# Optimization experiments

Measured on AMD Instinct MI355X. Metric: run time of the kernel, lower is better.

## Reference

```python
import math
import jax, jax.numpy as jnp
from jax import lax
import numpy as np

D_MODEL = 1024
BATCH = 2
SEQ = 8192
DEPTH = 4

D_MIX = 2 * D_MODEL
D_BRANCH = D_MIX // 4
CONV_W = 4
EPS = 1e-6

LRU_HEADS = 8
LRU_HDIM = D_BRANCH // LRU_HEADS
LRU_C = 8.0
S5_GROUP = 16
S5_GROUPS = D_BRANCH // S5_GROUP
S5_STATE = 64
GLA_HEADS = 4
GLA_DK = D_BRANCH // 2
GLA_HK = GLA_DK // GLA_HEADS
GLA_HV = D_BRANCH // GLA_HEADS
GLA_RANK = 16
GLA_TAU = 16.0
GLA_CHUNK = 64
SSD_HDIM = 64
SSD_HEADS = D_BRANCH // SSD_HDIM
SSD_GROUPS = 2
SSD_HPG = SSD_HEADS // SSD_GROUPS
SSD_STATE = 128
SSD_CHUNK = 64
SSD_CONV_DIM = D_BRANCH + 2 * SSD_GROUPS * SSD_STATE

IN_SIZES = (
    D_BRANCH, D_BRANCH,
    D_BRANCH, D_BRANCH,
    GLA_DK, GLA_DK, D_BRANCH, D_BRANCH, GLA_RANK,
    D_BRANCH, SSD_CONV_DIM, SSD_HEADS,
)
D_IN = sum(IN_SIZES)


F32 = jnp.float32


def rmsnorm(x, w):
    xf = x.astype(F32)
    y = xf * lax.rsqrt(jnp.mean(xf * xf, axis=-1, keepdims=True) + EPS)
    return (y * w.astype(F32)).astype(x.dtype)


def causal_dwconv(x, w, b):
    c = x.shape[-1]
    y = lax.conv_general_dilated(x, w[:, None, :].astype(x.dtype), window_strides=(1,),
                                 padding=[(CONV_W - 1, 0)],
                                 dimension_numbers=("NWC", "WIO", "NWC"),
                                 feature_group_count=c)
    return y + b.astype(x.dtype)


def _linear_combine(e1, e2):
    a1, b1 = e1
    a2, b2 = e2
    return a1 * a2, a2 * b1 + b2


def _complex_linear_combine(e1, e2):
    a1r, a1i, b1r, b1i = e1
    a2r, a2i, b2r, b2i = e2
    return (a2r * a1r - a2i * a1i, a2r * a1i + a2i * a1r,
            a2r * b1r - a2i * b1i + b2r, a2r * b1i + a2i * b1r + b2i)


def rglru_mixer(xa, za, conv_w, conv_b, w_r, b_r, w_i, b_i, lru_l):
    bsz, s, _ = xa.shape
    u = causal_dwconv(xa, conv_w, conv_b).astype(F32)
    uh = u.reshape(bsz, s, LRU_HEADS, LRU_HDIM)
    r = jax.nn.sigmoid(jnp.einsum("bshi,hij->bshj", uh, w_r.astype(F32)).reshape(bsz, s, D_BRANCH) + b_r.astype(F32))
    i = jax.nn.sigmoid(jnp.einsum("bshi,hij->bshj", uh, w_i.astype(F32)).reshape(bsz, s, D_BRANCH) + b_i.astype(F32))
    log_a = -LRU_C * r * jax.nn.softplus(-lru_l.astype(F32))
    a = jnp.exp(log_a)
    mult = jnp.sqrt(-jnp.expm1(2.0 * log_a))
    _, h = lax.associative_scan(_linear_combine, (a, mult * i * u), axis=1)
    return h * jax.nn.silu(za.astype(F32))


def s5_mixer(ub, zb, lam_re, lam_im, log_dt, b_re, b_im, c_re, c_im, d_skip, glu_w, glu_b):
    bsz, s, _ = ub.shape
    u = ub.astype(F32)
    ug = u.reshape(bsz, s, S5_GROUPS, S5_GROUP)
    lr = lam_re.astype(F32)
    li = lam_im.astype(F32)
    dt = jnp.exp(log_dt.astype(F32))[:, None]
    mag = jnp.exp(lr * dt)
    ab_re = mag * jnp.cos(li * dt)
    ab_im = mag * jnp.sin(li * dt)
    den = lr * lr + li * li
    nr = ab_re - 1.0
    coef_re = (nr * lr + ab_im * li) / den
    coef_im = (ab_im * lr - nr * li) / den
    br = b_re.astype(F32)
    bi = b_im.astype(F32)
    bb_re = coef_re[..., None] * br - coef_im[..., None] * bi
    bb_im = coef_re[..., None] * bi + coef_im[..., None] * br
    bu_re = jnp.einsum("bsgp,gnp->bsgn", ug, bb_re)
    bu_im = jnp.einsum("bsgp,gnp->bsgn", ug, bb_im)
    a_re = jnp.broadcast_to(ab_re, bu_re.shape)
    a_im = jnp.broadcast_to(ab_im, bu_re.shape)
    _, _, st_re, st_im = lax.associative_scan(_complex_linear_combine, (a_re, a_im, bu_re, bu_im), axis=1)
    y = (jnp.einsum("bsgn,gpn->bsgp", st_re, c_re.astype(F32))
         - jnp.einsum("bsgn,gpn->bsgp", st_im, c_im.astype(F32)))
    y = y.reshape(bsz, s, D_BRANCH) + d_skip.astype(F32) * u
    y = jax.nn.gelu(y)
    y = y * jax.nn.sigmoid(y @ glu_w.astype(F32) + glu_b.astype(F32))
    return y * jax.nn.silu(zb.astype(F32))


def gla_mixer(q, k, v, zc, g_low, w_gate, b_gate, norm_w):
    bsz, s, _ = q.shape
    nc = s // GLA_CHUNK
    shp = (bsz, nc, GLA_CHUNK, GLA_HEADS, -1)
    q = q.astype(F32).reshape(shp) * (GLA_HK ** -0.5)
    k = k.astype(F32).reshape(shp)
    v = v.astype(F32).reshape(shp)
    logits = g_low.astype(F32) @ w_gate.astype(F32) + b_gate.astype(F32)
    g = (jax.nn.log_sigmoid(logits) / GLA_TAU).reshape(shp)
    gc = jnp.cumsum(g, axis=2)
    g_last = gc[:, :, -1:]
    q_dec = q * jnp.exp(gc)
    k_inv = k * jnp.exp(-gc)
    k_end = k * jnp.exp(g_last - gc)
    mask = jnp.tril(jnp.ones((GLA_CHUNK, GLA_CHUNK), dtype=bool))
    scores = jnp.where(mask, jnp.einsum("bnihd,bnjhd->bnhij", q_dec, k_inv), 0.0)
    o_intra = jnp.einsum("bnhij,bnjhe->bnihe", scores, v)
    chunk_kv = jnp.einsum("bnjhd,bnjhe->bnhde", k_end, v)
    decay = jnp.exp(g_last[:, :, 0])

    def step(state, inp):
        dec, kv = inp
        return dec[..., None] * state + kv, state

    init = jnp.zeros((bsz, GLA_HEADS, GLA_HK, GLA_HV), F32)
    _, prev = lax.scan(step, init, (jnp.moveaxis(decay, 1, 0), jnp.moveaxis(chunk_kv, 1, 0)))
    prev = jnp.moveaxis(prev, 0, 1)
    o = o_intra + jnp.einsum("bnihd,bnhde->bnihe", q_dec, prev)
    o = o * lax.rsqrt(jnp.mean(o * o, axis=-1, keepdims=True) + EPS) * norm_w.astype(F32)
    o = o.reshape(bsz, s, D_BRANCH)
    return o * jax.nn.silu(zc.astype(F32))


def ssd_mixer(zd, xbc, dt_raw, conv_w, conv_b, dt_bias, a_log, d_skip, norm_w):
    bsz, s, _ = zd.shape
    nc = s // SSD_CHUNK
    xbc = jax.nn.silu(causal_dwconv(xbc, conv_w, conv_b).astype(F32))
    xs, bm, cm = jnp.split(xbc, [D_BRANCH, D_BRANCH + SSD_GROUPS * SSD_STATE], axis=-1)
    x = xs.reshape(bsz, nc, SSD_CHUNK, SSD_GROUPS, SSD_HPG, SSD_HDIM)
    bm = bm.reshape(bsz, nc, SSD_CHUNK, SSD_GROUPS, SSD_STATE)
    cm = cm.reshape(bsz, nc, SSD_CHUNK, SSD_GROUPS, SSD_STATE)
    dt = jax.nn.softplus(dt_raw.astype(F32) + dt_bias.astype(F32))
    a = -jnp.exp(a_log.astype(F32))
    dt_t = jnp.moveaxis((dt).reshape(bsz, nc, SSD_CHUNK, SSD_GROUPS, SSD_HPG), 2, -1)
    a_cum = jnp.cumsum(jnp.moveaxis((dt * a).reshape(bsz, nc, SSD_CHUNK, SSD_GROUPS, SSD_HPG), 2, -1), axis=-1)
    mask = jnp.tril(jnp.ones((SSD_CHUNK, SSD_CHUNK), dtype=bool))
    diff = a_cum[..., :, None] - a_cum[..., None, :]
    seg = jnp.where(mask, jnp.exp(jnp.where(mask, diff, 0.0)), 0.0)
    cb = jnp.einsum("bnigs,bnjgs->bngij", cm, bm)
    m = cb[:, :, :, None] * seg * dt_t[..., None, :]
    y_diag = jnp.einsum("bnghij,bnjghp->bnighp", m, x)
    decay_end = jnp.exp(a_cum[..., -1:] - a_cum) * dt_t
    states = jnp.einsum("bnjgs,bnghj,bnjghp->bnghps", bm, decay_end, x)
    chunk_decay = jnp.exp(a_cum[..., -1])

    def step(state, inp):
        dec, st = inp
        return dec[..., None, None] * state + st, state

    init = jnp.zeros((bsz, SSD_GROUPS, SSD_HPG, SSD_HDIM, SSD_STATE), F32)
    _, prev = lax.scan(step, init, (jnp.moveaxis(chunk_decay, 1, 0), jnp.moveaxis(states, 1, 0)))
    prev = jnp.moveaxis(prev, 0, 1)
    y_off = jnp.einsum("bnigs,bnghps,bnghi->bnighp", cm, prev, jnp.exp(a_cum))
    y = y_diag + y_off + d_skip.astype(F32).reshape(SSD_GROUPS, SSD_HPG)[:, :, None] * x
    y = y.reshape(bsz, s, D_BRANCH) * jax.nn.silu(zd.astype(F32))
    y = y * lax.rsqrt(jnp.mean(y * y, axis=-1, keepdims=True) + EPS) * norm_w.astype(F32)
    return y


def setup_inputs(seed: int = 0) -> dict:
    key = jax.random.key(seed)
    ks = jax.random.split(key, 40)
    nrm = lambda k, shape, scale: jax.random.normal(k, shape, F32) * scale
    uni = lambda k, shape, lo, hi: jax.random.uniform(k, shape, F32, lo, hi)
    L = DEPTH
    x = jax.random.normal(ks[0], (BATCH, SEQ, D_MODEL), F32)
    norm_w = 1.0 + nrm(ks[1], (L, D_MODEL), 0.02)
    w_in = nrm(ks[2], (L, D_MODEL, D_IN), D_MODEL ** -0.5)
    lru_conv_w = nrm(ks[3], (L, CONV_W, D_BRANCH), CONV_W ** -0.5)
    lru_conv_b = nrm(ks[4], (L, D_BRANCH), 0.02)
    lru_w_r = nrm(ks[5], (L, LRU_HEADS, LRU_HDIM, LRU_HDIM), LRU_HDIM ** -0.5)
    lru_b_r = nrm(ks[6], (L, D_BRANCH), 0.02)
    lru_w_i = nrm(ks[7], (L, LRU_HEADS, LRU_HDIM, LRU_HDIM), LRU_HDIM ** -0.5)
    lru_b_i = nrm(ks[8], (L, D_BRANCH), 0.02)
    p = uni(ks[9], (L, D_BRANCH), 0.9, 0.999) ** (1.0 / LRU_C)
    lru_l = jnp.log(p) - jnp.log1p(-p)
    n_idx = jnp.arange(S5_STATE, dtype=F32)
    s5_lam_re = -0.5 + nrm(ks[10], (L, S5_GROUPS, S5_STATE), 0.01)
    s5_lam_im = math.pi * n_idx + nrm(ks[11], (L, S5_GROUPS, S5_STATE), 0.01)
    s5_log_dt = uni(ks[12], (L, S5_GROUPS), math.log(1e-3), math.log(1e-1))
    s5_b_re = nrm(ks[13], (L, S5_GROUPS, S5_STATE, S5_GROUP), (2.0 * S5_GROUP) ** -0.5)
    s5_b_im = nrm(ks[14], (L, S5_GROUPS, S5_STATE, S5_GROUP), (2.0 * S5_GROUP) ** -0.5)
    s5_c_re = nrm(ks[15], (L, S5_GROUPS, S5_GROUP, S5_STATE), (2.0 * S5_STATE) ** -0.5)
    s5_c_im = nrm(ks[16], (L, S5_GROUPS, S5_GROUP, S5_STATE), (2.0 * S5_STATE) ** -0.5)
    s5_d = nrm(ks[17], (L, D_BRANCH), 1.0)
    s5_glu_w = nrm(ks[18], (L, D_BRANCH, D_BRANCH), D_BRANCH ** -0.5)
    s5_glu_b = nrm(ks[19], (L, D_BRANCH), 0.02)
    gla_w_gate = nrm(ks[20], (L, GLA_RANK, GLA_DK), GLA_RANK ** -0.5)
    gla_b_gate = nrm(ks[21], (L, GLA_DK), 0.1)
    gla_norm_w = 1.0 + nrm(ks[22], (L, GLA_HV), 0.02)
    ssd_conv_w = nrm(ks[23], (L, CONV_W, SSD_CONV_DIM), CONV_W ** -0.5)
    ssd_conv_b = nrm(ks[24], (L, SSD_CONV_DIM), 0.02)
    dt0 = jnp.exp(uni(ks[25], (L, SSD_HEADS), math.log(1e-3), math.log(1e-1)))
    ssd_dt_bias = dt0 + jnp.log(-jnp.expm1(-dt0))
    ssd_a_log = jnp.log(uni(ks[26], (L, SSD_HEADS), 1.0, 16.0))
    ssd_d = 1.0 + nrm(ks[27], (L, SSD_HEADS), 0.1)
    ssd_norm_w = 1.0 + nrm(ks[28], (L, D_BRANCH), 0.02)
# ... rest of the reference not shown
```

## Files before the change

kernel.hip:

```cpp
#include <hip/hip_runtime.h>
#include <hip/hip_cooperative_groups.h>
#include <cstdio>
#include <cstdint>
namespace cg = cooperative_groups;

#ifndef DBG_MASK
#define DBG_MASK 0xFFF
#endif
#ifndef PROBE_DUP
#define PROBE_DUP 0
#endif
#ifndef PROBE_MIX
#define PROBE_MIX 0
#endif
#ifndef MK_PER_PHASE
#define MK_PER_PHASE 0
#endif

namespace pg8 {
#define PG8_LAS __attribute__((address_space(3)))
typedef unsigned short bf16_t;
typedef short bf16x8 __attribute__((ext_vector_type(8)));
typedef float f32x4 __attribute__((ext_vector_type(4)));
typedef unsigned u32x4 __attribute__((ext_vector_type(4)));
// ... 332 lines not shown
    LAS f32x2* P = (LAS f32x2*)lds;
    LAS f32x2* BL = P + 32 * 64;
    LAS f32x2* CL = BL + 64 * 16;
    unsigned char* tb = a.ws + WS_S5T + (size_t)l * S5T_LAYER;
    const float dt = expf(a.in[I_SLDT][l * 32 + g]);
    const float* LR = a.in[I_SLR] + l * 2048 + g * 64; const float* LI = a.in[I_SLI] + l * 2048 + g * 64;
    for (int idx = tid; idx < 2048; idx += NTHR) { const int dd = idx >> 6, n = idx & 63, d = dh * 32 + dd;
        const float m = expf(LR[n] * dt * (float)d), ang = LI[n] * dt * (float)d; const f32x2 v = {m * cosf(ang), m * sinf(ang)}; P[dd * 64 + n] = v;
        if (dh == 0 && d <= 16) ((f32x2*)(tb + S5T_PW))[(g * 64 + n) * 17 + d] = v;
        if (dh == 0 && d == 1) ((f32x2*)(tb + S5T_AB))[g * 64 + n] = v; }
    for (int idx = tid; idx < 1024; idx += NTHR) { const int n = idx >> 4, q = idx & 15; const float lr = LR[n], li = LI[n];
        const float mag = expf(lr * dt), abr = mag * cosf(li * dt), abi = mag * sinf(li * dt), den = lr * lr + li * li, nr = abr - 1.0f;
        const float cr = (nr * lr + abi * li) / den, ci = (abi * lr - nr * li) / den;
        const float br = a.in[I_SBR][((size_t)(l * 32 + g) * 64 + n) * 16 + q], bi = a.in[I_SBI][((size_t)(l * 32 + g) * 64 + n) * 16 + q];
        const f32x2 v = {cr * br - ci * bi, cr * bi + ci * br}; BL[n * 16 + q] = v;
        if (dh == 0) { bf16* BC = (bf16*)(tb + S5T_BC); BC[(g * 128 + n) * 16 + q] = (bf16)f2bf(v.x); BC[(g * 128 + 64 + n) * 16 + q] = (bf16)f2bf(v.y); } }
    for (int idx = tid; idx < 1024; idx += NTHR) { const int p = idx >> 6, n = idx & 63;
        const f32x2 v = {a.in[I_SCR][((size_t)(l * 32 + g) * 16 + p) * 64 + n], a.in[I_SCI][((size_t)(l * 32 + g) * 16 + p) * 64 + n]}; CL[p * 64 + n] = v;
        if (dh == 0) { bf16* CC = (bf16*)(tb + S5T_CC); CC[(g * 16 + p) * 128 + 2 * n] = (bf16)f2bf(v.x); CC[(g * 16 + p) * 128 + 2 * n + 1] = (bf16)f2bf(-v.y); } }
    if (dh == 0 && tid < 64) { const float m64 = expf(64.0f * LR[tid] * dt), ang = 64.0f * LI[tid] * dt; const f32x2 v = {m64 * cosf(ang), m64 * sinf(ang)}; ((f32x2*)(tb + S5T_A64))[g * 64 + tid] = v; }
    __syncthreads();
    { const int pq = tid & 255, p = pq >> 4, q = pq & 15, dq = tid >> 8; float s[16];
#pragma unroll
      for (int i = 0; i < 16; ++i) s[i] = 0.f;
#pragma unroll 1
      for (int nh = 0; nh < 4; ++nh) { float cbr[16], cbi[16];
#pragma unroll
          for (int n = 0; n < 16; ++n) { const f32x2 cv = CL[p * 64 + nh * 16 + n], bv = BL[(nh * 16 + n) * 16 + q]; cbr[n] = cv.x * bv.x - cv.y * bv.y; cbi[n] = cv.x * bv.y + cv.y * bv.x; }
#pragma unroll
          for (int i = 0; i < 16; ++i) { const LAS f32x2* pp = P + (dq * 16 + i) * 64 + nh * 16; float t = 0.f;
#pragma unroll
              for (int n = 0; n < 16; ++n) { const f32x2 pw = pp[n]; t += cbr[n] * pw.x - cbi[n] * pw.y; }
              s[i] += t; } }
      bf16* KT = (bf16*)(tb + S5T_KT);
#pragma unroll
      for (int i = 0; i < 16; ++i) KT[((size_t)(g * 64 + dh * 32 + dq * 16 + i) * 16 + p) * 16 + q] = (bf16)f2bf(s[i]); }
    __syncthreads();
}

__device__ __forceinline__ void p0_prologue(const Args& a, LAS unsigned char* lds, int vcu, int G) {
    const int tid = opaque_tid(), lane = tid & 63, wave = __builtin_amdgcn_readfirstlane(tid >> 6);
    for (int item = vcu; item < DEPTH * 64; item += G) p0_s5_tables(a, lds, item);
    for (int idx = vcu * NTHR + tid; idx < DEPTH * 2 * 8 * 64 * 64; idx += G * NTHR) { const int i = idx & 63, j = (idx >> 6) & 63, h = (idx >> 12) & 7, gate = (idx >> 15) & 1, l = idx >> 16;
        ((bf16*)(a.ws + WS_LRW))[idx] = (bf16)f2bf(a.in[gate ? I_LWI : I_LWR][((size_t)(l * 8 + h) * 64 + i) * 64 + j]); }
    LAS float* scr = (LAS float*)(lds + wave * 16384);
    const int gw = vcu * NWAVES + wave, NGW = G * NWAVES;
    for (int it = gw; it < DEPTH * 128; it += NGW) { const int l = it >> 7;
        p0_transpose_item<false>(a.in[I_SGW] + (size_t)l * 512 * 512, 512, 512, 16, nullptr, (bf16*)(a.ws + WS_GLUT) + (size_t)l * 512 * 512, scr, it & 127, lane); }
    constexpr int I_IN = (DM / 64) * (NPAD / 32), I_OUT = (2048 / 64) * (DM / 32);
    for (int it = gw; it < DEPTH * (I_IN + I_OUT); it += NGW) {
        const int l = it / (I_IN + I_OUT); int r = it % (I_IN + I_OUT);
        if (r < I_IN) p0_transpose_item<true>(a.in[I_WIN] + (size_t)l * DM * DIN, DM, DIN, NPAD / 32, a.in[I_NORMW] + l * DM, (bf16*)(a.ws + WS_WIN) + (size_t)l * NPAD * DM, scr, r, lane);
        else p0_transpose_item<false>(a.in[I_WOUT] + (size_t)l * 2048 * DM, 2048, DM, DM / 32, nullptr, (bf16*)(a.ws + WS_WOUT) + (size_t)l * DM * 2048, scr, r - I_IN, lane);
    }
    float* rowss0 = (float*)(a.ws + WS_PART);
    for (int m0 = gw; m0 < T; m0 += 4 * NGW) {
        f32x4 v[4][4];
#pragma unroll
        for (int r = 0; r < 4; ++r)
#pragma unroll
            for (int j = 0; j < 4; ++j) v[r][j] = ((const GAS f32x4*)(a.in[I_X] + (size_t)(m0 + r * NGW) * DM) + lane)[64 * j];
        PIN_MEM();
#pragma unroll
        for (int r = 0; r < 4; ++r) { const int m = m0 + r * NGW; float s = 0.f;
            GAS unsigned long long* o8 = (GAS unsigned long long*)((bf16*)a.out + (size_t)m * DM) + lane;
#pragma unroll
            for (int j = 0; j < 4; ++j) { const f32x4 x = v[r][j]; s += (x.x * x.x + x.y * x.y) + (x.z * x.z + x.w * x.w);
                o8[64 * j] = (unsigned long long)pk2(x.x, x.y) | ((unsigned long long)pk2(x.z, x.w) << 32); }
            s = wave_sum(s); if (lane < 16) rowss0[(size_t)m * 16 + lane] = lane == 0 ? s : 0.f; }
    }
}

__device__ __forceinline__ void ex_chunk(const Args& a, int l, int c) {
    const int tid = opaque_tid(), lane = tid & 63, w = __builtin_amdgcn_readfirstlane(tid >> 6), l15 = lane & 15, lq = lane >> 4;
    const int nt = w & 1, tt = w >> 1, t = c * 64 + 16 * tt + l15;
    const bf16* wp = (const bf16*)(a.ws + WS_WIN) + ((size_t)l * NPAD + PJ + 16 * nt + l15) * DM + 8 * lq;
    const bf16* xp = (const bf16*)a.out + (size_t)t * DM + 8 * lq;
    const float* rs = (const float*)(a.ws + WS_PART) + (size_t)l * T * 16 + (size_t)t * 16;
    const f32x4 p0 = *(const GAS f32x4*)(rs), p1 = *(const GAS f32x4*)(rs + 4), p2 = *(const GAS f32x4*)(rs + 8), p3 = *(const GAS f32x4*)(rs + 12);
    f32x4 acc = (f32x4){0.f, 0.f, 0.f, 0.f};
#pragma unroll 1
    for (int kb = 0; kb < 4; ++kb) { bf16x8 xf[8], yf[8];
#pragma unroll
        for (int k8 = 0; k8 < 8; ++k8) { xf[k8] = *(const GAS bf16x8*)(wp + 32 * (kb * 8 + k8)); yf[k8] = *(const GAS bf16x8*)(xp + 32 * (kb * 8 + k8)); }
        PIN_MEM();
#pragma unroll
        for (int k8 = 0; k8 < 8; ++k8) acc = mfma32(xf[k8], yf[k8], acc); }
    const float rsum = (((p0[0] + p0[1]) + (p0[2] + p0[3])) + ((p1[0] + p1[1]) + (p1[2] + p1[3]))) + (((p2[0] + p2[1]) + (p2[2] + p2[3])) + ((p3[0] + p3[1]) + (p3[2] + p3[3])));
    const float rstd = frsq(rsum * (1.0f / 1024.0f) + EPS);
    *(GAS f32x4*)((float*)(a.ws + WS_EX) + (size_t)t * 32 + 16 * nt + 4 * lq) = acc * rstd;
}

template <int CTRL> __device__ __forceinline__ float dppf(float old, float v) { return __builtin_bit_cast(float, __builtin_amdgcn_update_dpp(__builtin_bit_cast(int, old), __builtin_bit_cast(int, v), CTRL, 0xF, 0xF, false)); }
#define LRU_SCAN_STEP(CTRL) do { const float Ap = dppf<CTRL>(1.0f, A[mt]), Bp = dppf<CTRL>(0.0f, B[mt]); B[mt] = A[mt] * Bp + B[mt]; A[mt] = A[mt] * Ap; } while (0)
__device__ __forceinline__ void lru_chunk(const Args& a, int l, int c, bool fin, LAS unsigned char* lds, bool dry = false, bool conv_only = false) {
    const int tid = opaque_tid(), lane = tid & 63, h = __builtin_amdgcn_readfirstlane(tid >> 6), l15 = lane & 15, lq = lane >> 4;
    const int t0 = c * 64; const bool hp = (c % CPB) != 0;
    bf16* PR = (bf16*)(a.ws + WS_PROJ);
    bf16x8 yf[4][2];
#pragma unroll
    for (int ks = 0; ks < 2; ++ks) {
        const int i0 = h * 64 + 32 * ks + 8 * lq; float cw[4][8], cb[8];
#pragma unroll
        for (int v = 0; v < 4; ++v) { const f32x4 w0 = *(const GAS f32x4*)(a.in[I_LCW] + (size_t)(l * 4 + v) * 512 + i0), w1 = *(const GAS f32x4*)(a.in[I_LCW] + (size_t)(l * 4 + v) * 512 + i0 + 4);
            cw[v][0] = w0[0]; cw[v][1] = w0[1]; cw[v][2] = w0[2]; cw[v][3] = w0[3]; cw[v][4] = w1[0]; cw[v][5] = w1[1]; cw[v][6] = w1[2]; cw[v][7] = w1[3]; }
        { const f32x4 b0 = *(const GAS f32x4*)(a.in[I_LCB] + l * 512 + i0), b1 = *(const GAS f32x4*)(a.in[I_LCB] + l * 512 + i0 + 4);
          cb[0] = b0[0]; cb[1] = b0[1]; cb[2] = b0[2]; cb[3] = b0[3]; cb[4] = b1[0]; cb[5] = b1[1]; cb[6] = b1[2]; cb[7] = b1[3]; }
#pragma unroll
        for (int mt = 0; mt < 4; ++mt) { const int t = 16 * mt + l15; float u[8];
#pragma unroll
            for (int q = 0; q < 8; ++q) u[q] = cb[q];
#pragma unroll
            for (int v = 0; v < 4; ++v) { const int tt = t - 3 + v; const int row = (t0 + tt) < 0 ? 0 : (t0 + tt);
                v4u raw = *(const GAS v4u*)(PR + (size_t)row * PJ + A_X + i0);
                if (!(tt >= 0 || hp)) raw = (v4u){0u, 0u, 0u, 0u};
                u[0] += cw[v][0] * bflo(raw.x); u[1] += cw[v][1] * bfhi(raw.x); u[2] += cw[v][2] * bflo(raw.y); u[3] += cw[v][3] * bfhi(raw.y);
                u[4] += cw[v][4] * bflo(raw.z); u[5] += cw[v][5] * bfhi(raw.z); u[6] += cw[v][6] * bflo(raw.w); u[7] += cw[v][7] * bfhi(raw.w); }
            v4u pk; pk.x = pk2(u[0], u[1]); pk.y = pk2(u[2], u[3]); pk.z = pk2(u[4], u[5]); pk.w = pk2(u[6], u[7]); yf[mt][ks] = __builtin_bit_cast(bf16x8, pk); }
    }
    if (conv_only) {
#pragma unroll
        for (int mt = 0; mt < 4; ++mt) { asm volatile("" :: "v"(yf[mt][0]), "v"(yf[mt][1])); }
        return; }
    const bf16* WRt = (const bf16*)(a.ws + WS_LRW) + (size_t)((l * 2 + 0) * 8 + h) * 4096; const bf16* WIt = (const bf16*)(a.ws + WS_LRW) + (size_t)((l * 2 + 1) * 8 + h) * 4096;
#define LRU_LOADS(J, XR, XI, BR, BI, LL) do { const int ch0_ = h * 64 + 16 * (J) + 4 * lq; \
        _Pragma("unroll") for (int ks = 0; ks < 2; ++ks) { XR[ks] = *(const GAS bf16x8*)(WRt + (size_t)(16 * (J) + l15) * 64 + 32 * ks + 8 * lq); XI[ks] = *(const GAS bf16x8*)(WIt + (size_t)(16 * (J) + l15) * 64 + 32 * ks + 8 * lq); } \
        BR = *(const GAS f32x4*)(a.in[I_LBR] + l * 512 + ch0_); BI = *(const GAS f32x4*)(a.in[I_LBI] + l * 512 + ch0_); LL = *(const GAS f32x4*)(a.in[I_LL] + l * 512 + ch0_); \
        } while (0)
    bf16x8 cxr[2], cxi[2], nxr[2], nxi[2]; f32x4 br4, bi4, ll4, nbr, nbi, nll;
    LRU_LOADS(0, cxr, cxi, br4, bi4, ll4);
#pragma unroll 1
    for (int jt = 0; jt < 4; ++jt) {
        const int jn = jt < 3 ? jt + 1 : 3;
        LRU_LOADS(jn, nxr, nxi, nbr, nbi, nll);
        const int ch0 = h * 64 + 16 * jt + 4 * lq;
        f32x4 hin4 = (f32x4){0.f, 0.f, 0.f, 0.f}; v2u czv[4];
#pragma unroll
        for (int mt = 0; mt < 4; ++mt) czv[mt] = (v2u){0u, 0u};
        if (fin) { hin4 = *(const GAS f32x4*)((const float*)(a.ws + WS_LRUH) + (size_t)c * 512 + ch0);
#pragma unroll
            for (int mt = 0; mt < 4; ++mt) czv[mt] = *(const GAS v2u*)(PR + (size_t)(t0 + 16 * mt + l15) * PJ + A_Z + ch0); }
        PIN_MEM();
        f32x4 ar[4], ai[4], au[4];
#pragma unroll
        for (int mt = 0; mt < 4; ++mt) { ar[mt] = (f32x4){0.f, 0.f, 0.f, 0.f}; ai[mt] = ar[mt]; au[mt] = ar[mt]; }
#pragma unroll
        for (int ks = 0; ks < 2; ++ks) {
            bf16x8 xu = (bf16x8){0, 0, 0, 0, 0, 0, 0, 0};
#pragma unroll
            for (int e = 0; e < 8; ++e) xu[e] = (32 * ks + 8 * lq + e == 16 * jt + l15) ? (short)0x3F80 : (short)0;
#pragma unroll
            for (int mt = 0; mt < 4; ++mt) { ar[mt] = mfma32(cxr[ks], yf[mt][ks], ar[mt]); ai[mt] = mfma32(cxi[ks], yf[mt][ks], ai[mt]); au[mt] = mfma32(xu, yf[mt][ks], au[mt]); }
        }
        float hv[4][4];
#pragma unroll
        for (int r = 0; r < 4; ++r) {
            const float sp = softplus(-ll4[r]); float A[4], B[4];
#pragma unroll
            for (int mt = 0; mt < 4; ++mt) { const float rg = sigm(ar[mt][r] + br4[r]), ig = sigm(ai[mt][r] + bi4[r]); const float la = -8.0f * rg * sp;
                A[mt] = fexp(la); B[mt] = fsqrt(neg_expm1(2.0f * la)) * ig * au[mt][r]; }
#pragma unroll
            for (int mt = 0; mt < 4; ++mt) { LRU_SCAN_STEP(0x111); LRU_SCAN_STEP(0x112); LRU_SCAN_STEP(0x114); LRU_SCAN_STEP(0x118); }
            float Ac = 1.0f, Bc = 0.0f;
#pragma unroll
            for (int mt = 0; mt < 4; ++mt) { B[mt] = A[mt] * Bc + B[mt]; A[mt] = A[mt] * Ac; Ac = __shfl(A[mt], (lane & 48) | 15); Bc = __shfl(B[mt], (lane & 48) | 15); }
            if (fin) {
#pragma unroll
                for (int mt = 0; mt < 4; ++mt) hv[mt][r] = B[mt] + A[mt] * hin4[r];
            } else if (l15 == 15) { float* E = (float*)(a.ws + WS_LRUE) + ((size_t)c * 512 + ch0 + r) * 2; E[0] = A[3]; E[1] = B[3]; }
        }
        if (fin) {
#pragma unroll
            for (int mt = 0; mt < 4; ++mt) { GAS v2u* zp = (GAS v2u*)(PR + (size_t)(t0 + 16 * mt + l15) * PJ + A_Z + ch0); const v2u zv = czv[mt];
                v2u o; o.x = pk2(hv[mt][0] * silu(bflo(zv.x)), hv[mt][1] * silu(bfhi(zv.x))); o.y = pk2(hv[mt][2] * silu(bflo(zv.y)), hv[mt][3] * silu(bfhi(zv.y))); if (dry) asm volatile("" :: "v"(o.x), "v"(o.y)); else *zp = o; }
        }
#pragma unroll
        for (int ks = 0; ks < 2; ++ks) { cxr[ks] = nxr[ks]; cxi[ks] = nxi[ks]; }
        br4 = nbr; bi4 = nbi; ll4 = nll;
    }
#undef LRU_LOADS
}

constexpr int UBP = 520;
__device__ __forceinline__ void s5_local(const Args& a, int l, int c) {
    const int tid = opaque_tid(), lane = tid & 63, w = __builtin_amdgcn_readfirstlane(tid >> 6), l15 = lane & 15, lq = lane >> 4;
    const int t0 = c * 64;
    const bf16* PR = (const bf16*)(a.ws + WS_PROJ);
    const unsigned char* tb = a.ws + WS_S5T + (size_t)l * S5T_LAYER;
    const bf16* BC = (const bf16*)(tb + S5T_BC); const f32x2* PW = (const f32x2*)(tb + S5T_PW);
    f32x2* ST = (f32x2*)(a.ws + WS_S5ST) + (size_t)c * 2048;
#pragma unroll 2
    for (int k = 0; k < 4; ++k) {
        const int g = 4 * w + k; bf16x4 yf[4], xr[4], xi[4]; f32x2 wb[4][4], st[4][4];
#pragma unroll
        for (int nt = 0; nt < 4; ++nt) yf[nt] = *(const GAS bf16x4*)(PR + (size_t)(t0 + 16 * nt + l15) * PJ + B_U + g * 16 + 4 * lq);
#pragma unroll
        for (int mt = 0; mt < 4; ++mt) { xr[mt] = *(const GAS bf16x4*)(BC + ((size_t)g * 128 + 16 * mt + l15) * 16 + 4 * lq); xi[mt] = *(const GAS bf16x4*)(BC + ((size_t)g * 128 + 64 + 16 * mt + l15) * 16 + 4 * lq);
#pragma unroll
            for (int r = 0; r < 4; ++r) { const int n = 16 * mt + 4 * lq + r; wb[mt][r] = PW[(g * 64 + n) * 17 + (15 - l15)]; st[mt][r] = PW[(g * 64 + n) * 17 + 16]; } }
        PIN_MEM();
#pragma unroll
        for (int mt = 0; mt < 4; ++mt) {
            f32x4 ar[4], ai[4];
#pragma unroll
            for (int nt = 0; nt < 4; ++nt) { ar[nt] = mfma16(xr[mt], yf[nt], (f32x4){0.f, 0.f, 0.f, 0.f}); ai[nt] = mfma16(xi[mt], yf[nt], (f32x4){0.f, 0.f, 0.f, 0.f}); }
#pragma unroll
            for (int r = 0; r < 4; ++r) {
                const int n = 16 * mt + 4 * lq + r; const f32x2 s16 = st[mt][r];
                float er = 0.f, ei = 0.f, wr = wb[mt][r].x, wi = wb[mt][r].y;
#pragma unroll
                for (int nt = 3; nt >= 0; --nt) { const float br = ar[nt][r], bi = ai[nt][r]; er += wr * br - wi * bi; ei += wr * bi + wi * br;
                    const float nwr = wr * s16.x - wi * s16.y, nwi = wr * s16.y + wi * s16.x; wr = nwr; wi = nwi; }
                er += dppf<0x111>(0.f, er); ei += dppf<0x111>(0.f, ei); er += dppf<0x112>(0.f, er); ei += dppf<0x112>(0.f, ei);
                er += dppf<0x114>(0.f, er); ei += dppf<0x114>(0.f, ei); er += dppf<0x118>(0.f, er); ei += dppf<0x118>(0.f, ei);
                if (l15 == 15) { const f32x2 v = {er, ei}; ST[g * 64 + n] = v; }
            }
        }
    }
}
__device__ __forceinline__ void s5_out(const Args& a, int l, int c, LAS unsigned char* lds, bool dry = false) {
    const int tid = opaque_tid(), lane = tid & 63, w = __builtin_amdgcn_readfirstlane(tid >> 6), l15 = lane & 15, lq = lane >> 4;
    const int t0 = c * 64;
    LAS bf16* ub = (LAS bf16*)lds;
    bf16* PR = (bf16*)(a.ws + WS_PROJ);
    { v4u ut[8];
#pragma unroll
      for (int i = 0; i < 8; ++i) { const int idx = tid + NTHR * i, row = idx >> 6, c8 = idx & 63; ut[i] = *(const GAS v4u*)(PR + (size_t)(t0 + row) * PJ + B_U + c8 * 8); }
      PIN_MEM();
      for (int idx = tid; idx < 16 * 65; idx += NTHR) { const int row = idx / 65, c8 = idx % 65; *(LAS v4u*)(ub + row * UBP + c8 * 8) = (v4u){0u, 0u, 0u, 0u}; }
#pragma unroll
      for (int i = 0; i < 8; ++i) { const int idx = tid + NTHR * i, row = idx >> 6, c8 = idx & 63; *(LAS v4u*)(ub + (16 + row) * UBP + c8 * 8) = ut[i]; } }
    __syncthreads();
    const unsigned char* tb = a.ws + WS_S5T + (size_t)l * S5T_LAYER;
    const bf16* KT = (const bf16*)(tb + S5T_KT); const bf16* CC = (const bf16*)(tb + S5T_CC); const f32x2* PW = (const f32x2*)(tb + S5T_PW);
    const f32x2* ST = (const f32x2*)(a.ws + WS_S5ST) + (size_t)c * 2048;
#define S5_KLOAD(dst, kb) do { _Pragma("unroll") for (int k8 = 0; k8 < 8; ++k8) dst[k8] = *(const GAS bf16x8*)(kp + (size_t)(2 * ((kb) * 8 + k8)) * 256); } while (0)
#define S5_KMMA(src, kb) do { _Pragma("unroll") for (int k8 = 0; k8 < 8; ++k8) { _Pragma("unroll") for (int it = (kb); it < 4; ++it) { \
        const bf16x8 yf = *(const LAS bf16x8*)(up + (16 * it - 2 * ((kb) * 8 + k8)) * UBP); acc[it] = mfma32(src[k8], yf, acc[it]); } } } while (0)
#pragma unroll 1
    for (int k = 0; k < 4; ++k) {
        const int g = 4 * w + k; f32x4 acc[4];
#pragma unroll
        for (int it = 0; it < 4; ++it) acc[it] = (f32x4){0.f, 0.f, 0.f, 0.f};
        const bf16* kp = KT + ((size_t)(g * 64 + (lq >> 1)) * 16 + l15) * 16 + 8 * (lq & 1);
        const LAS bf16* up = ub + (16 + l15 - (lq >> 1)) * UBP + g * 16 + 8 * (lq & 1);
        bf16x8 ka[8], kc[8];
        S5_KLOAD(ka, 0); S5_KLOAD(kc, 1); PIN_MEM();
        S5_KMMA(ka, 0);
        S5_KLOAD(ka, 2); PIN_MEM();
        S5_KMMA(kc, 1);
        bf16x8 xfc[4]; f32x2 pb[4][4], ps[4][4], sv[4][4];
        S5_KLOAD(kc, 3);
#pragma unroll
        for (int ks2 = 0; ks2 < 4; ++ks2) { xfc[ks2] = *(const GAS bf16x8*)(CC + ((size_t)g * 16 + l15) * 128 + 32 * ks2 + 8 * lq);
#pragma unroll
            for (int m = 0; m < 4; ++m) { const int n = 16 * ks2 + 4 * lq + m; pb[ks2][m] = PW[(g * 64 + n) * 17 + l15 + 1]; ps[ks2][m] = PW[(g * 64 + n) * 17 + 16]; sv[ks2][m] = ST[g * 64 + n]; } }
        const f32x4 dsk = *(const GAS f32x4*)(a.in[I_SD] + l * 512 + g * 16 + 4 * lq);
        PIN_MEM();
        S5_KMMA(ka, 2);
        S5_KMMA(kc, 3);
#pragma unroll
        for (int ks2 = 0; ks2 < 4; ++ks2) {
            float pr[4], pi[4];
#pragma unroll
            for (int m = 0; m < 4; ++m) { pr[m] = pb[ks2][m].x; pi[m] = pb[ks2][m].y; }
#pragma unroll
            for (int it = 0; it < 4; ++it) {
                v4u zz; unsigned zw[4];
#pragma unroll
                for (int m = 0; m < 4; ++m) { const float sr = sv[ks2][m].x, si = sv[ks2][m].y, qr = ps[ks2][m].x, qi = ps[ks2][m].y;
                    const float zr = pr[m] * sr - pi[m] * si, zi = pr[m] * si + pi[m] * sr; zw[m] = pk2(zr, zi);
                    const float nr = pr[m] * qr - pi[m] * qi, ni = pr[m] * qi + pi[m] * qr; pr[m] = nr; pi[m] = ni; }
                zz.x = zw[0]; zz.y = zw[1]; zz.z = zw[2]; zz.w = zw[3];
                acc[it] = mfma32(xfc[ks2], __builtin_bit_cast(bf16x8, zz), acc[it]);
            }
        }
#pragma unroll
        for (int it = 0; it < 4; ++it) { LAS v2u* p = (LAS v2u*)(ub + (16 + 16 * it + l15) * UBP + g * 16 + 4 * lq); const v2u uv = *p;
            const float y0 = gelu_tanh(acc[it][0] + dsk[0] * bflo(uv.x)), y1 = gelu_tanh(acc[it][1] + dsk[1] * bfhi(uv.x)), y2 = gelu_tanh(acc[it][2] + dsk[2] * bflo(uv.y)), y3 = gelu_tanh(acc[it][3] + dsk[3] * bfhi(uv.y));
            v2u o; o.x = pk2(y0, y1); o.y = pk2(y2, y3); *p = o; }
    }
#undef S5_KLOAD
#undef S5_KMMA
    {
        f32x4 acc[4][4]; v2u zv[4][4]; f32x4 gb[4];
        const bf16* wp = (const bf16*)(a.ws + WS_GLUT) + (size_t)l * 512 * 512 + (size_t)(64 * w + l15) * 512 + 8 * lq;
        bf16x8 xa[4], xb[4];
#pragma unroll
        for (int jt = 0; jt < 4; ++jt) { xa[jt] = *(const GAS bf16x8*)(wp + (size_t)(16 * jt) * 512); gb[jt] = *(const GAS f32x4*)(a.in[I_SGB] + l * 512 + 64 * w + 16 * jt + 4 * lq);
#pragma unroll
            for (int tt = 0; tt < 4; ++tt) { zv[jt][tt] = *(const GAS v2u*)(PR + (size_t)(t0 + 16 * tt + l15) * PJ + B_Z + 64 * w + 16 * jt + 4 * lq); acc[jt][tt] = (f32x4){0.f, 0.f, 0.f, 0.f}; } }
        PIN_MEM();
        __syncthreads();
        const LAS bf16* yp = ub + (16 + l15) * UBP + 8 * lq;
#define S5_GMMA(xf, ks) do { bf16x8 yf[4]; _Pragma("unroll") for (int tt = 0; tt < 4; ++tt) yf[tt] = *(const LAS bf16x8*)(yp + (16 * tt) * UBP + 32 * (ks)); \
        _Pragma("unroll") for (int jt = 0; jt < 4; ++jt) _Pragma("unroll") for (int tt = 0; tt < 4; ++tt) acc[jt][tt] = mfma32(xf[jt], yf[tt], acc[jt][tt]); } while (0)
#pragma unroll 1
        for (int k2 = 0; k2 < 8; ++k2) {
#pragma unroll
            for (int jt = 0; jt < 4; ++jt) xb[jt] = *(const GAS bf16x8*)(wp + (size_t)(16 * jt) * 512 + 32 * (2 * k2 + 1));
            PIN_MEM();
            S5_GMMA(xa, 2 * k2);
            const int kn = k2 < 7 ? 2 * k2 + 2 : 15;
#pragma unroll
            for (int jt = 0; jt < 4; ++jt) xa[jt] = *(const GAS bf16x8*)(wp + (size_t)(16 * jt) * 512 + 32 * kn);
            PIN_MEM();
            S5_GMMA(xb, 2 * k2 + 1);
        }
#undef S5_GMMA
#pragma unroll
        for (int jt = 0; jt < 4; ++jt) { const int j0 = 64 * w + 16 * jt + 4 * lq;
#pragma unroll
            for (int tt = 0; tt < 4; ++tt) { const int t = 16 * tt + l15; const v2u yv = *(const LAS v2u*)(ub + (16 + t) * UBP + j0);
                GAS v2u* zp = (GAS v2u*)(PR + (size_t)(t0 + t) * PJ + B_Z + j0); const v2u zz = zv[jt][tt];
                const float o0 = bflo(yv.x) * sigm(acc[jt][tt][0] + gb[jt][0]) * silu(bflo(zz.x)), o1 = bfhi(yv.x) * sigm(acc[jt][tt][1] + gb[jt][1]) * silu(bfhi(zz.x));
                const float o2 = bflo(yv.y) * sigm(acc[jt][tt][2] + gb[jt][2]) * silu(bflo(zz.y)), o3 = bfhi(yv.y) * sigm(acc[jt][tt][3] + gb[jt][3]) * silu(bfhi(zz.y));
                v2u o; o.x = pk2(o0, o1); o.y = pk2(o2, o3); if (dry) asm volatile("" :: "v"(o.x), "v"(o.y)); else *zp = o; } }
    }
    __syncthreads();
}

__device__ __forceinline__ void s5_chunk(const Args& a, int l, int c, bool fin, LAS unsigned char* lds, bool dry = false) { if (fin) s5_out(a, l, c, lds, dry); else s5_local(a, l, c); }

constexpr int QP = 264, VPF = 520, SPP = 72;
constexpr int GLA_QD = 0, GLA_KI = 33792, GLA_VV = 67584, GLA_SS = 134144, GLA_GT = 134144, GLA_GLW = 136192;
__device__ __forceinline__ void gla_chunk(const Args& a, int l, int c, bool fin, LAS unsigned char* lds, bool dry = false) {
    const int tid = opaque_tid(), lane = tid & 63, w = __builtin_amdgcn_readfirstlane(tid >> 6), l15 = lane & 15, lq = lane >> 4; const int t0 = c * 64;
    LAS bf16* QD = (LAS bf16*)(lds + GLA_QD); LAS bf16* KI = (LAS bf16*)(lds + GLA_KI); LAS bf16* VV = (LAS bf16*)(lds + GLA_VV); LAS bf16* SS = (LAS bf16*)(lds + GLA_SS);
    LAS float* GT = (LAS float*)(lds + GLA_GT); LAS float* GLW = (LAS float*)(lds + GLA_GLW);
    bf16* PR = (bf16*)(a.ws + WS_PROJ); const float* EX = (const float*)(a.ws + WS_EX);
    bf16* KV = (bf16*)(a.ws + WS_GLA) + (size_t)c * 32768;
    const int d = tid & 255, half = tid >> 8; float g[32]; unsigned short kraw[32], qraw[32];
    { float wg[16]; v4u vt[8];
// ... 266 lines not shown
            const int b = isS ? (jj >> 6) : (jj >> 5), r0 = (isS ? (jj & 63) : (jj & 31)) * 1024, h = r0 >> 13, r = r0 + 2 * tid;
            if (isS) { if (tid < CPB) dl[tid] = ((const float*)(a.ws + WS_SDEC))[(size_t)(b * CPB + tid) * 8 + h]; }
            else { for (int i = tid; i < CPB * 64; i += NTHR) dl[i] = ((const float*)(a.ws + WS_GDEC))[(size_t)(b * CPB + (i >> 6)) * 256 + h * 64 + (i & 63)]; }
            const int cstride = isS ? 131072 : 65536;
            const __amdgpu_buffer_rsrc_t rs = __builtin_amdgcn_make_buffer_rsrc((void*)(a.ws + (isS ? WS_SSD : WS_GLA) + (size_t)b * CPB * cstride), (short)0, CPB * cstride, 0x00020000);
            __syncthreads();
            float s0 = 0.f, s1 = 0.f; const int d = r & 63;
#pragma unroll 1
            for (int n0 = 0; n0 < CPB; n0 += 64) { unsigned kv[64];
#pragma unroll
                for (int q = 0; q < 64; ++q) kv[q] = __builtin_amdgcn_raw_buffer_load_b32(rs, r * 2, (n0 + q) * cstride, 0);
                asm volatile("s_waitcnt vmcnt(0)" ::: "memory");
#pragma unroll
                for (int q = 0; q < 64; ++q) { float d0, d1; if (isS) { d0 = dl[n0 + q]; d1 = d0; } else { const f32x2 dd = *(const LAS f32x2*)(dl + (n0 + q) * 64 + d); d0 = dd.x; d1 = dd.y; }
                    __builtin_amdgcn_raw_buffer_store_b32(pk2(s0, s1), rs, r * 2, (n0 + q) * cstride, 0); s0 = d0 * s0 + bflo(kv[q]); s1 = d1 * s1 + bfhi(kv[q]);
                    if ((q & 15) == 15) PIN_MEM(); } }
            __syncthreads();
        } else if (j < 200) {
            const int e2 = (j - 192) * NTHR + tid, b = e2 >> 11, gn = e2 & 2047;
            const float* A64 = (const float*)(a.ws + WS_S5T + (size_t)l * S5T_LAYER + S5T_A64); const float ar = A64[gn * 2], ai = A64[gn * 2 + 1];
            f32x2* p = (f32x2*)(a.ws + WS_S5ST) + (size_t)b * CPB * 2048 + gn; float sr = 0.f, si = 0.f;
#pragma unroll 1
            for (int n0 = 0; n0 < CPB; n0 += 32) { f32x2 ev[32];
#pragma unroll
                for (int q = 0; q < 32; ++q) ev[q] = p[(size_t)(n0 + q) * 2048];
                asm volatile("s_waitcnt vmcnt(0)" ::: "memory");
#pragma unroll
                for (int q = 0; q < 32; ++q) { const f32x2 o = {sr, si}; p[(size_t)(n0 + q) * 2048] = o; const float nr = ar * sr - ai * si + ev[q].x, ni = ar * si + ai * sr + ev[q].y; sr = nr; si = ni; } }
        } else {
            const int e2 = (j - 200) * NTHR + tid, b = e2 >> 9, ch = e2 & 511;
            const f32x2* E = (const f32x2*)(a.ws + WS_LRUE) + (size_t)b * CPB * 512 + ch; float* H = (float*)(a.ws + WS_LRUH) + (size_t)b * CPB * 512 + ch; float hs = 0.f;
#pragma unroll 1
            for (int n0 = 0; n0 < CPB; n0 += 32) { f32x2 ev[32];
#pragma unroll
                for (int q = 0; q < 32; ++q) ev[q] = E[(size_t)(n0 + q) * 512];
#pragma unroll
                for (int q = 0; q < 32; ++q) { H[(size_t)(n0 + q) * 512] = hs; hs = ev[q].x * hs + ev[q].y; } }
        }
    }
}

__device__ __forceinline__ void final_norm(const Args& a, int vcu, int G) {
    const int tid = opaque_tid(), lane = tid & 63, wave = tid >> 6; const int gw = vcu * NWAVES + wave, NGW = G * NWAVES;
    const float* rowss = (const float*)(a.ws + WS_PART) + (size_t)DEPTH * T * 16;
    for (int m = gw; m < T; m += NGW) {
        float rsum = 0.f;
#pragma unroll
        for (int q = 0; q < 16; ++q) rsum += rowss[(size_t)m * 16 + q];
        const float rstd = 1.0f / sqrtf(rsum * (1.0f / 1024.0f) + EPS);
        const GAS v2u* xr = (const GAS v2u*)((const bf16*)(a.ws + WS_XBF) + (size_t)m * DM) + lane; GAS f32x4* orow = (GAS f32x4*)(a.out + (size_t)m * DM) + lane; const GAS f32x4* wr = (const GAS f32x4*)(a.in[I_NFW]) + lane;
        v2u xv[4];
#pragma unroll
        for (int j = 0; j < 4; ++j) xv[j] = xr[64 * j];
#pragma unroll
        for (int j = 0; j < 4; ++j) { const f32x4 w = wr[64 * j]; f32x4 v = (f32x4){bflo(xv[j].x), bfhi(xv[j].x), bflo(xv[j].y), bfhi(xv[j].y)}; v = v * rstd * w; orow[64 * j] = v; }
    }
}

#define XB_TMO      128
#define XB_XCNT(j)  (256  + 64 * (j))
#define XB_XSUB(j)  (1280 + 64 * (j))
#define XB_XGEN(j)  (2304 + 64 * (j))
#define XB_TOP      3328
#define XB_TOPGEN   3392
#define XCD_BAR_WORDS 3456
#define XB_SPIN_CAP (1u << 22)
__device__ __forceinline__ unsigned xb_ld(unsigned* p)              { return __hip_atomic_load(p, __ATOMIC_RELAXED, __HIP_MEMORY_SCOPE_AGENT); }
__device__ __forceinline__ unsigned xb_add(unsigned* p, unsigned v) { return __hip_atomic_fetch_add(p, v, __ATOMIC_RELAXED, __HIP_MEMORY_SCOPE_AGENT); }
__device__ __forceinline__ unsigned xb_xcc_id() { return (unsigned)__builtin_amdgcn_s_getreg((3 << 11) | 20) & 0xFu; }
#define XB_SPIN(cond, bar) do { unsigned _sp = 0; while (cond) { __builtin_amdgcn_s_sleep(1); \
    if ((++_sp & 255u) == 0u) { if (xb_ld(&(bar)[XB_TMO])) break; if (_sp > XB_SPIN_CAP) { atomicAdd(&(bar)[XB_TMO], 1u); break; } } } } while (0)
struct XcdBarrier { unsigned* bar; unsigned x; volatile LAS unsigned* st; };
__device__ __forceinline__ XcdBarrier xcd_barrier_post(unsigned* bar, volatile LAS unsigned* st) {
    XcdBarrier b; b.bar = bar; b.x = xb_xcc_id(); b.st = st;
    if (threadIdx.x == 0) (void)xb_add(&bar[XB_XCNT(b.x)], 1u);
    return b;
}
__device__ __forceinline__ void xcd_barrier_complete(unsigned* bar, unsigned x, unsigned& nloc, unsigned& nx) {
    const unsigned G = gridDim.x * gridDim.y * gridDim.z;
    unsigned sum, cnt, mine, sp = 0u;
    for (;;) {
        sum = 0u; cnt = 0u; mine = 0u;
#pragma unroll
        for (unsigned j = 0; j < 16; ++j) { const unsigned c = xb_ld(&bar[XB_XCNT(j)]); sum += c; cnt += (c > 0u) ? 1u : 0u; mine = (j == x) ? c : mine; }
        if (sum == G) break;
        __builtin_amdgcn_s_sleep(1);
        if ((++sp & 255u) == 0u) { if (xb_ld(&bar[XB_TMO])) break; if (sp > XB_SPIN_CAP) { atomicAdd(&bar[XB_TMO], 1u); break; } }
    }
    nloc = mine > 0u ? mine : 1u; nx = cnt > 0u ? cnt : 1u;
}
__device__ __forceinline__ void xcd_barrier(const XcdBarrier& b) {
    asm volatile("s_waitcnt vmcnt(0)" ::: "memory");
    __syncthreads();
    if (threadIdx.x == 0) {
        unsigned* bar = b.bar;
        __builtin_amdgcn_s_waitcnt(0);
        unsigned nloc = b.st[0], nx = b.st[1];
        if (nloc == 0u) { xcd_barrier_complete(bar, b.x, nloc, nx); b.st[0] = nloc; b.st[1] = nx; }
        const unsigned old = xb_add(&bar[XB_XSUB(b.x)], 1u);
        const unsigned gen = old / nloc;
        if (old + 1u == (gen + 1u) * nloc) {
            __builtin_amdgcn_fence(__ATOMIC_RELEASE, "agent");
            asm volatile("s_waitcnt vmcnt(0)" ::: "memory");
            const unsigned og = xb_add(&bar[XB_TOP], 1u);
            const unsigned tg = og / nx;
            if (og + 1u == (tg + 1u) * nx) xb_add(&bar[XB_TOPGEN], 1u);
            else XB_SPIN(xb_ld(&bar[XB_TOPGEN]) == tg, bar);
            __builtin_amdgcn_fence(__ATOMIC_ACQUIRE, "agent");
            xb_add(&bar[XB_XGEN(b.x)], 1u);
            asm volatile("s_waitcnt vmcnt(0)" ::: "memory");
        } else {
            XB_SPIN(xb_ld(&bar[XB_XGEN(b.x)]) == gen, bar);
            __builtin_amdgcn_fence(__ATOMIC_ACQUIRE, "agent");
            asm volatile("s_waitcnt vmcnt(0)" ::: "memory");
        }
    }
    __syncthreads();
}

constexpr int N_PHASES = 2 + 5 * DEPTH;
__global__ void __launch_bounds__(NTHR, 2) mega_fwd(Args args) {
    extern __shared__ __attribute__((aligned(16))) unsigned char lds_raw[];
    LAS unsigned char* lds = (LAS unsigned char*)lds_raw;
    const int G = gridDim.x, bx = blockIdx.x; const int vcu = (G % 8 == 0) ? (bx % 8) * (G / 8) + bx / 8 : bx;
    const int lo = args.ph_lo, hi = args.ph_hi;
    float* rowss = (float*)(args.ws + WS_PART);
    volatile LAS unsigned* bst = (volatile LAS unsigned*)(lds + LDS_BYTES - 64);
    if (threadIdx.x < 2) bst[threadIdx.x] = 0u;
    __syncthreads();
    XcdBarrier xbar = xcd_barrier_post((unsigned*)(args.ws + WS_CTL), bst);
    constexpr int N_EXTRA = PROBE_DUP == 0 ? 0 : (PROBE_DUP == 3 ? 4 : 1);
    for (int sq = lo; sq < hi + N_EXTRA; ++sq) {
        int ph = sq;
        if (PROBE_DUP == 1) ph = sq <= 1 ? sq : sq - 1;
        if (PROBE_DUP == 2) ph = sq <= 2 ? sq : sq - 1;
        if (PROBE_DUP == 3) ph = sq <= 4 ? sq : sq - 4;
        if (PROBE_DUP == 4) ph = sq <= 5 ? sq : sq - 1;
        if (PROBE_DUP == 5) ph = sq <= 0 ? sq : sq - 1;
        if (PROBE_DUP == 6) ph = sq <= N_PHASES - 1 ? sq : sq - 1;
        if (ph == 0) { if (DBG_MASK & 1) p0_prologue(args, lds, vcu, G); }
        else if (ph == N_PHASES - 1) { if (DBG_MASK & 256) final_norm(args, vcu, G); }
        else {
            const int l = (ph - 1) / 5, sub = (ph - 1) % 5;
            if (sub == 0) { if (DBG_MASK & 2) {
                pg8::Gemm g{(const bf16*)args.out, (const bf16*)(args.ws + WS_WIN) + (size_t)l * NPAD * DM, T, PJ, DM, DM, 512};
                pg8::StaticOrder S; S.init(T, PJ, G, bx);
                pg8::EpiProj E{(bf16*)(args.ws + WS_PROJ), (float*)(args.ws + WS_EX), rowss + (size_t)l * T * 16, PJ};
                pg8::gemm_phase<pg8::EpiProj, pg8::StaticOrder, true, true>(lds, g, S, E);
                for (int c = vcu; c < NCHUNK; c += G) ex_chunk(args, l, c); }
            } else if (sub == 1 || sub == 3) {
                const bool fin = (sub == 3);
                for (int c = vcu; c < NCHUNK; c += G) {
                    if (PROBE_MIX == 1 && !fin) lru_chunk(args, l, c, false, lds); if (PROBE_MIX == 9 && !fin) lru_chunk(args, l, c, false, lds, false, true); if (PROBE_MIX == 5 && fin) lru_chunk(args, l, c, true, lds, true);
                    lru_chunk(args, l, c, fin, lds);
                    if (PROBE_MIX == 2 && !fin) s5_chunk(args, l, c, false, lds); if (PROBE_MIX == 6 && fin) s5_chunk(args, l, c, true, lds, true);
                    s5_chunk(args, l, c, fin, lds);
                    if (PROBE_MIX == 3 && !fin) gla_chunk(args, l, c, false, lds); if (PROBE_MIX == 7 && fin) gla_chunk(args, l, c, true, lds, true);
                    gla_chunk(args, l, c, fin, lds);
                    if (PROBE_MIX == 4 && !fin) ssd_chunk(args, l, c, false, lds); if (PROBE_MIX == 8 && fin) ssd_chunk(args, l, c, true, lds, true);
                    ssd_chunk(args, l, c, fin, lds); }
            } else if (sub == 2) { if (DBG_MASK & 64) scan_phase(args, l, vcu, G, lds); }
            else if (DBG_MASK & 128) {
                pg8::Gemm g{(const bf16*)(args.ws + WS_PROJ), (const bf16*)(args.ws + WS_WOUT) + (size_t)l * DM * 2048, T, DM, 2048, PJ, 1280};
                pg8::StaticOrder S; S.init(T, DM, G, bx);
                pg8::EpiOut E{l == 0 ? args.in[I_X] : nullptr, (const bf16*)args.out, l == DEPTH - 1 ? (bf16*)(args.ws + WS_XBF) : (bf16*)args.out, rowss + (size_t)(l + 1) * T * 16};
                pg8::gemm_phase<pg8::EpiOut, pg8::StaticOrder, true, true>(lds, g, S, E);
            }
        }
        if (sq + 1 < hi + N_EXTRA) { xcd_barrier(xbar); }
    }
}

extern "C" void kernel_launch(void* const* d_in, const int* in_sizes, int n_in, void* d_out, int out_size, void* d_ws, size_t ws_size, hipStream_t stream) {
    static int grid = 0;
    if (grid == 0) {
        if (n_in != 31 || out_size != T * DM || ws_size < WS_END) { fprintf(stderr, "kernel_launch: unexpected shapes (n_in %d out %d ws %zu need %zu)\n", n_in, out_size, ws_size, (size_t)WS_END); grid = -1; return; }
        int dev = 0, cus = 0, per_cu = 0;
        if (hipGetDevice(&dev) != hipSuccess || hipDeviceGetAttribute(&cus, hipDeviceAttributeMultiprocessorCount, dev) != hipSuccess) { grid = -1; return; }
        if (hipFuncSetAttribute((const void*)mega_fwd, hipFuncAttributeMaxDynamicSharedMemorySize, LDS_BYTES) != hipSuccess) { fprintf(stderr, "kernel_launch: hipFuncSetAttribute failed\n"); grid = -1; return; }
        if (hipOccupancyMaxActiveBlocksPerMultiprocessor(&per_cu, (const void*)mega_fwd, NTHR, LDS_BYTES) != hipSuccess || per_cu < 1) { fprintf(stderr, "kernel_launch: occupancy query says %d blocks/CU\n", per_cu); (void)hipGetLastError(); per_cu = 1; }
        grid = cus;
        fprintf(stderr, "kernel_launch: grid %d (per_cu %d)\n", grid, per_cu);
    }
    if (grid < 0) return;
    (void)hipMemsetAsync((char*)d_ws + WS_CTL, 0, CTL_ZERO_BYTES, stream);
    Args a{};
    for (int i = 0; i < 31; ++i) a.in[i] = (const float*)d_in[i];
    a.out = (float*)d_out; a.ws = (unsigned char*)d_ws;
#if MK_PER_PHASE
    for (int ph = 0; ph < N_PHASES; ++ph) { a.ph_lo = ph; a.ph_hi = ph + 1; hipLaunchKernelGGL(mega_fwd, dim3(grid), dim3(NTHR), LDS_BYTES, stream, a); }
#else
    a.ph_lo = 0; a.ph_hi = N_PHASES;
    void* kargs[] = {&a};
    hipError_t e = hipLaunchCooperativeKernel((const void*)mega_fwd, dim3(grid), dim3(NTHR), kargs, LDS_BYTES, stream);
    if (e != hipSuccess) fprintf(stderr, "kernel_launch: cooperative launch failed: %s\n", hipGetErrorString(e));
#endif
}
```

Before: 2.322 ms.

## Cache packed RG-LRU local scan coefficients to skip recompute in final pass

In the first chunk pass, the RG-LRU branch now stores each position's local cumulative (A, B) scan pair, packed as bf16, in a scratch region inside the output buffer. The final pass no longer reruns the gate MFMAs and the intra-chunk scan. A new lightweight lru_out kernel reads the cached pairs, applies the carried-in state and the SiLU gate, and writes the result. This trades recompute for extra global writes and reads, and lowers the precision of A and B to bf16.

```diff
diff --git a/kernel.hip b/kernel.hip
--- a/kernel.hip
+++ b/kernel.hip
@@ -508,7 +508,7 @@
 #pragma unroll
             for (int mt = 0; mt < 4; ++mt) { ar[mt] = mfma32(cxr[ks], yf[mt][ks], ar[mt]); ai[mt] = mfma32(cxi[ks], yf[mt][ks], ai[mt]); au[mt] = mfma32(xu, yf[mt][ks], au[mt]); }
         }
-        float hv[4][4];
+        float hv[4][4]; unsigned cpk[4][4];
 #pragma unroll
         for (int r = 0; r < 4; ++r) {
             const float sp = softplus(-ll4[r]); float A[4], B[4];
@@ -523,7 +523,16 @@
             if (fin) {
 #pragma unroll
                 for (int mt = 0; mt < 4; ++mt) hv[mt][r] = B[mt] + A[mt] * hin4[r];
-            } else if (l15 == 15) { float* E = (float*)(a.ws + WS_LRUE) + ((size_t)c * 512 + ch0 + r) * 2; E[0] = A[3]; E[1] = B[3]; }
+            } else {
+#pragma unroll
+                for (int mt = 0; mt < 4; ++mt) cpk[mt][r] = pk2(A[mt], B[mt]);
+                if (l15 == 15) { float* E = (float*)(a.ws + WS_LRUE) + ((size_t)c * 512 + ch0 + r) * 2; E[0] = A[3]; E[1] = B[3]; }
+            }
+        }
+        if (!fin) {
+#pragma unroll
+            for (int mt = 0; mt < 4; ++mt) { v4u o; o.x = cpk[mt][0]; o.y = cpk[mt][1]; o.z = cpk[mt][2]; o.w = cpk[mt][3];
+                *(GAS v4u*)((unsigned*)a.out + (size_t)8388608 + (size_t)(t0 + 16 * mt + l15) * 512 + ch0) = o; }
         }
         if (fin) {
 #pragma unroll
@@ -535,6 +544,25 @@
         br4 = nbr; bi4 = nbi; ll4 = nll;
     }
 #undef LRU_LOADS
+}
+
+__device__ __forceinline__ void lru_out(const Args& a, int l, int c, bool dry = false) {
+    const int tid = opaque_tid(), cg = tid & 63, tq = tid >> 6; const int t0 = c * 64;
+    bf16* PR = (bf16*)(a.ws + WS_PROJ); const unsigned* LC = (const unsigned*)a.out + (size_t)8388608;
+    const f32x4 h0 = *(const GAS f32x4*)((const float*)(a.ws + WS_LRUH) + (size_t)c * 512 + 8 * cg), h1 = *(const GAS f32x4*)((const float*)(a.ws + WS_LRUH) + (size_t)c * 512 + 8 * cg + 4);
+    v4u p0[8], p1[8], zz[8];
+#pragma unroll
+    for (int i = 0; i < 8; ++i) { const size_t t = (size_t)(t0 + 8 * tq + i);
+        p0[i] = *(const GAS v4u*)(LC + t * 512 + 8 * cg); p1[i] = *(const GAS v4u*)(LC + t * 512 + 8 * cg + 4); zz[i] = *(const GAS v4u*)(PR + t * PJ + A_Z + 8 * cg); }
+    PIN_MEM();
+#pragma unroll
+    for (int i = 0; i < 8; ++i) { const size_t t = (size_t)(t0 + 8 * tq + i);
+        const float y0 = (bfhi(p0[i].x) + bflo(p0[i].x) * h0[0]) * silu(bflo(zz[i].x)), y1 = (bfhi(p0[i].y) + bflo(p0[i].y) * h0[1]) * silu(bfhi(zz[i].x));
+        const float y2 = (bfhi(p0[i].z) + bflo(p0[i].z) * h0[2]) * silu(bflo(zz[i].y)), y3 = (bfhi(p0[i].w) + bflo(p0[i].w) * h0[3]) * silu(bfhi(zz[i].y));
+        const float y4 = (bfhi(p1[i].x) + bflo(p1[i].x) * h1[0]) * silu(bflo(zz[i].z)), y5 = (bfhi(p1[i].y) + bflo(p1[i].y) * h1[1]) * silu(bfhi(zz[i].z));
+        const float y6 = (bfhi(p1[i].z) + bflo(p1[i].z) * h1[2]) * silu(bflo(zz[i].w)), y7 = (bfhi(p1[i].w) + bflo(p1[i].w) * h1[3]) * silu(bfhi(zz[i].w));
+        v4u o; o.x = pk2(y0, y1); o.y = pk2(y2, y3); o.z = pk2(y4, y5); o.w = pk2(y6, y7);
+        if (dry) asm volatile("" :: "v"(o.x), "v"(o.y), "v"(o.z), "v"(o.w)); else *(GAS v4u*)(PR + t * PJ + A_Z + 8 * cg) = o; }
 }
 
 constexpr int UBP = 520;
@@ -1107,7 +1135,7 @@
                 const bool fin = (sub == 3);
                 for (int c = vcu; c < NCHUNK; c += G) {
                     if (PROBE_MIX == 1 && !fin) lru_chunk(args, l, c, false, lds); if (PROBE_MIX == 9 && !fin) lru_chunk(args, l, c, false, lds, false, true); if (PROBE_MIX == 5 && fin) lru_chunk(args, l, c, true, lds, true);
-                    lru_chunk(args, l, c, fin, lds);
+                    if (fin) lru_out(args, l, c); else lru_chunk(args, l, c, false, lds);
                     if (PROBE_MIX == 2 && !fin) s5_chunk(args, l, c, false, lds); if (PROBE_MIX == 6 && fin) s5_chunk(args, l, c, true, lds, true);
                     s5_chunk(args, l, c, fin, lds);
                     if (PROBE_MIX == 3 && !fin) gla_chunk(args, l, c, false, lds); if (PROBE_MIX == 7 && fin) gla_chunk(args, l, c, true, lds, true);
```

After: 2.235 ms. 1.04x faster.
